# Performance work log

Hardware: AMD Instinct MI355X
Metric: run time of the kernel (lower is better)

Reference implementation:

```python
"""One post-norm DeepNorm hybrid decoder layer with parallel head groups.

The mixing width is split into two head groups that read the same input x:
  group A: causal sliding-window (128) grouped-query attention with learned
           per-head attention sinks, computed in banded 128-query blocks;
  group B: DSA-style sparse attention. A lightweight indexer scores every
           causal key, I[t,s] = sum_h w[t,h] * relu(q_idx[t,h] . k_idx[s]).
           Each query keeps the top min(256, L/4) keys, gathers them and
           attends to them with shared-key/value (MQA) attention.
Each group's output is multiplied by a SiLU gate path of the group's width.
The gated outputs are concatenated and passed through one output projection.
The layer output is LayerNorm(alpha * x + y).

Inputs:
  x          (BATCH, SEQ, D_MODEL) float32
  positions  (BATCH, SEQ) int32
  per-layer parameters, each stacked over DEPTH.
Output:      (BATCH, SEQ, D_MODEL)
"""
import jax, jax.numpy as jnp
from jax import lax
import numpy as np

D_MODEL = 1024
BATCH = 2
SEQ = 8192
DEPTH = 1

HEAD_DIM = 64
D_MIX = D_MODEL
SWA_WIDTH = D_MIX // 2
SWA_Q_HEADS = SWA_WIDTH // HEAD_DIM
SWA_KV_HEADS = 2
SWA_GROUP = SWA_Q_HEADS // SWA_KV_HEADS
DSA_WIDTH = D_MIX - SWA_WIDTH
DSA_Q_HEADS = DSA_WIDTH // HEAD_DIM
IDX_HEADS = 4
IDX_DIM = 64
WINDOW = 128
BLOCK = 128
TOPK_MAX = 256
ROPE_THETA = 10000.0
LN_EPS = 1e-5
ALPHA = (2.0 * DEPTH) ** 0.25
BETA = (8.0 * DEPTH) ** -0.25
COLUMN_SIZES = (
    SWA_Q_HEADS * HEAD_DIM,
    SWA_KV_HEADS * HEAD_DIM,
    SWA_KV_HEADS * HEAD_DIM,
    SWA_WIDTH,
    DSA_Q_HEADS * HEAD_DIM,
    HEAD_DIM,
    HEAD_DIM,
    DSA_WIDTH,
    IDX_HEADS * IDX_DIM,
    IDX_DIM,
    IDX_HEADS,
)
VALUE_COLUMNS = (2, 6)
N_COLS = sum(COLUMN_SIZES)


def rope(x, pos):
    d = x.shape[-1]
    inv = ROPE_THETA ** (-jnp.arange(0, d, 2, dtype=jnp.float32) / d)
    ang = pos.astype(jnp.float32)[:, :, None, None] * inv
    cos, sin = jnp.cos(ang), jnp.sin(ang)
    x1, x2 = jnp.split(x.astype(jnp.float32), 2, axis=-1)
    return jnp.concatenate([x1 * cos - x2 * sin, x2 * cos + x1 * sin], axis=-1).astype(x.dtype)


def layer_norm(x, g, b):
    xf = x.astype(jnp.float32)
    mu = jnp.mean(xf, axis=-1, keepdims=True)
    var = jnp.mean(jnp.square(xf - mu), axis=-1, keepdims=True)
    y = (xf - mu) * lax.rsqrt(var + LN_EPS) * g.astype(jnp.float32) + b.astype(jnp.float32)
    return y.astype(x.dtype)


def sliding_window_sink_attention(q, k, v, sinks):
    b, s, _, d = q.shape
    nb = s // BLOCK
    qb = q.reshape(b, nb, BLOCK, SWA_KV_HEADS, SWA_GROUP, d)

    def with_prev(t):
        t = t.reshape(b, nb, BLOCK, SWA_KV_HEADS, d)
        prev = jnp.pad(t[:, :-1], ((0, 0), (1, 0), (0, 0), (0, 0), (0, 0)))
        return jnp.concatenate([prev, t], axis=2)

    kk, vv = with_prev(k), with_prev(v)
    logits = jnp.einsum('bnqgrd,bnkgd->bngrqk', qb, kk).astype(jnp.float32) * (d ** -0.5)
    blk = jnp.arange(nb)[:, None, None]
    qpos = blk * BLOCK + jnp.arange(BLOCK)[None, :, None]
    kpos = (blk - 1) * BLOCK + jnp.arange(2 * BLOCK)[None, None, :]
    rel = qpos - kpos
    mask = (rel >= 0) & (rel < WINDOW) & (kpos >= 0)
    logits = jnp.where(mask[None, :, None, None], logits, -jnp.inf)
    sink = jnp.broadcast_to(
        sinks.astype(jnp.float32).reshape(SWA_KV_HEADS, SWA_GROUP)[None, None, :, :, None, None],
        logits.shape[:-1] + (1,))
    probs = jax.nn.softmax(jnp.concatenate([logits, sink], axis=-1), axis=-1)[..., :-1]
    out = jnp.einsum('bngrqk,bnkgd->bnqgrd', probs.astype(v.dtype), vv)
    return out.reshape(b, s, SWA_Q_HEADS * d)


def dsa_sparse_attention(q, k, v, q_idx, k_idx, w_idx):
    b, s, h, d = q.shape
    n_sel = min(TOPK_MAX, s // 4)
    nb = s // BLOCK
    key_pos = jnp.arange(s)

    def to_blocks(t):
        return jnp.moveaxis(t.reshape((b, nb, BLOCK) + t.shape[2:]), 1, 0)

    def one_block(args):
        qb, qib, wb, tpos = args
        rel = jax.nn.relu(jnp.einsum('bqhd,bsd->bqhs', qib, k_idx).astype(jnp.float32))
        score = jnp.einsum('bqhs,bqh->bqs', rel, wb.astype(jnp.float32))
        causal = key_pos[None, :] <= tpos[:, None]
        score = jnp.where(causal[None], score, -jnp.inf)
        _, idx = lax.top_k(score, n_sel)
        k_sel = jax.vmap(lambda kk, ii: kk[ii])(k, idx)
        v_sel = jax.vmap(lambda vv, ii: vv[ii])(v, idx)
        logits = jnp.einsum('bqhd,bqkd->bhqk', qb, k_sel).astype(jnp.float32) * (d ** -0.5)
        valid = idx <= tpos[None, :, None]
        logits = jnp.where(valid[:, None], logits, -jnp.inf)
        p = jax.nn.softmax(logits, axis=-1).astype(v.dtype)
        return jnp.einsum('bhqk,bqkd->bqhd', p, v_sel)

    qpos = jnp.arange(s).reshape(nb, BLOCK)
    out = lax.map(one_block, (to_blocks(q), to_blocks(q_idx), to_blocks(w_idx), qpos))
    return jnp.moveaxis(out, 0, 1).reshape(b, s, h * d)


def hybrid_layer(x, positions, w_in, b_in, sinks, w_out, b_out, ln_gain, ln_bias):
    b, s, _ = x.shape
    hcat = jnp.einsum('bsd,dc->bsc', x, w_in) + b_in
    splits = np.cumsum(COLUMN_SIZES)[:-1].tolist()
    aq, ak, av, ag, bq, bk, bv, bg, iq, ik, iw = jnp.split(hcat, splits, axis=-1)
    aq = rope(aq.reshape(b, s, SWA_Q_HEADS, HEAD_DIM), positions)
    ak = rope(ak.reshape(b, s, SWA_KV_HEADS, HEAD_DIM), positions)
    av = av.reshape(b, s, SWA_KV_HEADS, HEAD_DIM)
    a_out = sliding_window_sink_attention(aq, ak, av, sinks) * jax.nn.silu(ag)
    bq = rope(bq.reshape(b, s, DSA_Q_HEADS, HEAD_DIM), positions)
    bk = rope(bk.reshape(b, s, 1, HEAD_DIM), positions)[:, :, 0]
    iq = rope(iq.reshape(b, s, IDX_HEADS, IDX_DIM), positions)
    ik = rope(ik.reshape(b, s, 1, IDX_DIM), positions)[:, :, 0]
    iw = iw * (IDX_HEADS ** -0.5 * IDX_DIM ** -0.5)
    b_mix = dsa_sparse_attention(bq, bk, bv, iq, ik, iw) * jax.nn.silu(bg)
    y = jnp.einsum('bsc,cd->bsd', jnp.concatenate([a_out, b_mix], axis=-1), w_out) + b_out
    return layer_norm(ALPHA * x + y, ln_gain, ln_bias)


def setup_inputs(seed: int = 0) -> dict:
    key = jax.random.key(seed)
    ks = jax.random.split(key, 9)
    x = jax.random.normal(ks[0], (BATCH, SEQ, D_MODEL), jnp.float32)
    positions = jnp.broadcast_to(jnp.arange(SEQ, dtype=jnp.int32), (BATCH, SEQ))
    col_scale = jnp.concatenate([
        jnp.full((n,), BETA if i in VALUE_COLUMNS else 1.0, jnp.float32)
        for i, n in enumerate(COLUMN_SIZES)])
    w_in = jax.random.normal(ks[1], (DEPTH, D_MODEL, N_COLS), jnp.float32) * (D_MODEL ** -0.5) * col_scale
    b_in = 0.02 * jax.random.normal(ks[2], (DEPTH, N_COLS), jnp.float32)
    swa_sinks = jax.random.normal(ks[3], (DEPTH, SWA_Q_HEADS), jnp.float32)
    w_out = jax.random.normal(ks[4], (DEPTH, D_MIX, D_MODEL), jnp.float32) * (D_MIX ** -0.5) * BETA
    b_out = 0.02 * jax.random.normal(ks[5], (DEPTH, D_MODEL), jnp.float32)
    ln_gain = 1.0 + 0.02 * jax.random.normal(ks[6], (DEPTH, D_MODEL), jnp.float32)
    ln_bias = 0.02 * jax.random.normal(ks[7], (DEPTH, D_MODEL), jnp.float32)
    return {"x": x, "positions": positions, "w_in": w_in, "b_in": b_in,
            "swa_sinks": swa_sinks, "w_out": w_out, "b_out": b_out,
            "ln_gain": ln_gain, "ln_bias": ln_bias}


def reference(x, positions, w_in, b_in, swa_sinks, w_out, b_out, ln_gain, ln_bias):
    h = x
    for layer in range(DEPTH):
        h = hybrid_layer(h, positions, w_in[layer], b_in[layer], swa_sinks[layer],
                         w_out[layer], b_out[layer], ln_gain[layer], ln_bias[layer])
    return h
```

## Files before the change

### kernel.hip

```cpp
#include <hip/hip_runtime.h>
#include <hip/hip_cooperative_groups.h>
#include <cstdio>
#include <cstdint>
namespace cg = cooperative_groups;
namespace pg8 {
#define PG8_LAS __attribute__((address_space(3)))
typedef unsigned short bf16_t;
typedef short bf16x8 __attribute__((ext_vector_type(8)));
typedef float f32x4 __attribute__((ext_vector_type(4)));
typedef unsigned u32x4 __attribute__((ext_vector_type(4)));
constexpr int BM = 256, BK = 64, HALF = 128, HTB = HALF * BK * 2  , STAGE_BYTES = 8 * HTB, NXCD = 8, WGM = 8;

__host__ __device__ __forceinline__ int lds_byte(int r, int c) { const int st = (r >> 4) * 2 + (c >> 5), rr = r & 15, cc = c & 31, ob = rr * 64 + cc * 2; return st * 1024 + (ob ^ (((ob >> 9) & 1) << 5)); }
__host__ __device__ __forceinline__ void stage_rc(int b, int& R, int& C) { const int st = b / 1024, sb = b % 1024, swz = sb ^ (((sb >> 9) & 1) << 5); R = (st >> 1) * 16 + swz / 64; C = (st & 1) * 32 + (swz % 64) / 2; }
__host__ __device__ __forceinline__ int perm32(int rho) { const int n = rho >> 4, i = rho & 15; return 8 * (i >> 2) + 4 * n + (i & 3); }

struct Unit { int pm, pn; };
struct Gemm { const bf16_t* A; const bf16_t* Bt; int M, N, K; };

struct StaticOrder {
    int nM, nN, nwg, G, c;
    __host__ __device__ void init(int M, int N, int G_, int c_) { nM = M / BM; nN = N / BM; nwg = nM * nN; G = G_; c = c_; }
    __host__ __device__ bool next(int i, Unit& u) const {
        const long L = (long)i * G + c; if (L >= nwg) return false;
// ... 93 lines not shown
            PG8_BAR; PG8_WAIT_L(0); PG8_MMA(1, 0, At, B0); PG8_BAR; PG8_SCHED;
            PG8_STAGE(PG8_SB(1, 1), b3 + hstep, voffB);
            PG8_WAIT_V(6); PG8_BAR; PG8_MMA(1, 1, At, B1); PG8_BAR;
            }
        }
        if constexpr (ALIGN_EPI) { if (wr == 0) PG8_BAR; }
        if constexpr (!Epi::AFTER_DRAIN) { E(acc, cur, wr, wc, fr, fq); S.done(cur); }
        if (!has_next) break;
#pragma unroll
        for (int a = 0; a < 2; ++a)
#pragma unroll
            for (int b = 0; b < 2; ++b)
#pragma unroll
                for (int m = 0; m < 4; ++m)
#pragma unroll
                    for (int n = 0; n < 2; ++n) acc[a][b][m][n] = (f32x4){0.f, 0.f, 0.f, 0.f};
        cur = nxt; cA = nA; cB = nB; ++ui;
        if constexpr (ALIGN_EPI) { if (wr == 1) PG8_BAR; }
    }
    PG8_WAIT_V(0);
    if constexpr (!ALIGN_EPI) { if (wr == 0) PG8_BAR; }
    PG8_BAR;
    if constexpr (Epi::AFTER_DRAIN) { E.fused(acc, cur, wr, wc, fr, fq, lds, wid, lane); S.done(cur); }
#undef PG8_SA
#undef PG8_SB
#undef PG8_STAGE
#undef PG8_LDA
#undef PG8_LDB
#undef PG8_MMA
#undef PG8_WAIT_V
#undef PG8_WAIT_L
#undef PG8_BAR
#undef PG8_SCHED
}
}
#define LAS __attribute__((address_space(3)))
typedef unsigned short bf16_t;
typedef short bf16x8 __attribute__((ext_vector_type(8)));
typedef short s16x4 __attribute__((ext_vector_type(4)));
typedef float f32x4 __attribute__((ext_vector_type(4)));
typedef float f32x2 __attribute__((ext_vector_type(2)));
typedef float f32x16 __attribute__((ext_vector_type(16)));
typedef unsigned u32x4 __attribute__((ext_vector_type(4)));
typedef unsigned u32x2 __attribute__((ext_vector_type(2)));
using pg8::cvt_pk_bf16;

constexpr int SEQ = 8192, NB = 2, M = NB * SEQ, DM = 1024, NCOL = 2756, NPAD = 2816, HP = 2752;
constexpr int C_AQ = 0, C_AK = 512, C_AV = 640, C_AG = 768, C_BQ = 1280, C_BK = 1792, C_BV = 1856, C_BG = 1920, C_IQ = 2432, C_IK = 2688, C_IW = 2752;
constexpr float LOG2E = 1.4426950408889634f, QSCALE = 0.125f * LOG2E, LN_EPS = 1e-5f;
constexpr float ALPHA = 1.189207115002721f;
constexpr size_t MiB = 1u << 20;
constexpr size_t WS_CTL = 0, WS_BTIN = 2 * MiB, WS_BTOUT = 8 * MiB, WS_CS = 10 * MiB, WS_IW = 14 * MiB, WS_NSEL = 15 * MiB, WS_SEL = 16 * MiB,
                 WS_XN = 24 * MiB, WS_H = 56 * MiB, WS_MIX = 142 * MiB, WS_YPRE = 174 * MiB, WS_END = 238 * MiB;
constexpr int LDS_BYTES = 160768;
constexpr int NTHREADS = 512, NWAVES = 8;
#define MFMA32(a, b, c) __builtin_amdgcn_mfma_f32_32x32x16_bf16((a), (b), (c), 0, 0, 0)
#define LDSWAIT() asm volatile("s_waitcnt lgkmcnt(0)" ::: "memory")

__device__ __forceinline__ int crow(int i, int h) { return (i & 3) + 8 * (i >> 2) + 4 * h; }
__device__ __forceinline__ int swap45(int c) { return (c & ~48) | ((c & 16) << 1) | ((c & 32) >> 1); }
__device__ __forceinline__ float bf2f(unsigned short b) { return __uint_as_float((unsigned)b << 16); }
__device__ __forceinline__ bf16x8 ldg16(const bf16_t* p) { return *(const bf16x8*)p; }
__device__ __forceinline__ bf16x8 pack8(const f32x16& x, int s) {
  u32x4 p; p.x = cvt_pk_bf16(x[8 * s + 0], x[8 * s + 1]); p.y = cvt_pk_bf16(x[8 * s + 2], x[8 * s + 3]); p.z = cvt_pk_bf16(x[8 * s + 4], x[8 * s + 5]); p.w = cvt_pk_bf16(x[8 * s + 6], x[8 * s + 7]);
  return __builtin_bit_cast(bf16x8, p);
}
__device__ __forceinline__ float relu1(float x) { return __builtin_amdgcn_fmed3f(x, 0.f, __builtin_inff()); }
__device__ __forceinline__ s16x4 tr_read(LAS unsigned char* p) { return __builtin_amdgcn_ds_read_tr16_b64_v4i16((LAS s16x4*)p); }

struct Args { const float* x; const int* pos; const float* w_in; const float* b_in; const float* sinks; const float* w_out; const float* b_out; const float* ln_g; const float* ln_b;
              float* out; unsigned char* ws; };

__device__ __forceinline__ void p0_transpose_item(const float* W, int N, bf16_t* WT, bool perm, LAS float* scr, int item, int nblk, int lane) {
  const int kb = item / nblk, nb = item % nblk, k0 = 64 * kb, n0 = 32 * nb;
  const int nn = n0 + (lane & 31);
#pragma unroll 8
  for (int i = 0; i < 32; ++i) { const int kk = 2 * i + (lane >> 5); scr[kk * 33 + (lane & 31)] = nn < N ? W[(size_t)(k0 + kk) * N + nn] : 0.f; }
  LDSWAIT();
  const int c = lane & 7;
#pragma unroll
  for (int j = 0; j < 4; ++j) { const int n = (lane >> 3) + 8 * j; const LAS float* s = scr + (8 * c) * 33 + n;
    u32x4 o; o.x = cvt_pk_bf16(s[0 * 33], s[1 * 33]); o.y = cvt_pk_bf16(s[2 * 33], s[3 * 33]); o.z = cvt_pk_bf16(s[4 * 33], s[5 * 33]); o.w = cvt_pk_bf16(s[6 * 33], s[7 * 33]);
    const int grow = perm ? swap45(n0 + n) : (n0 + n);
    *(u32x4*)(WT + (size_t)grow * 1024 + k0 + 8 * c) = o; }
  LDSWAIT();
}
__device__ __forceinline__ void p0_prologue(const Args& a, LAS unsigned char* lds) {
  const int tid = threadIdx.x, lane = tid & 63, wid = tid >> 6;
  const int gw = blockIdx.x * NWAVES + wid, NGW = gridDim.x * NWAVES;
  LAS float* scr = (LAS float*)(lds + wid * 16384);
  bf16_t* BTIN = (bf16_t*)(a.ws + WS_BTIN); bf16_t* BTOUT = (bf16_t*)(a.ws + WS_BTOUT);
  constexpr int NBI = NPAD / 32, I_IN = 16 * NBI, I_OUT = 16 * 32;
  for (int it = gw; it < I_IN + I_OUT; it += NGW) {
    if (it < I_IN) p0_transpose_item(a.w_in, NCOL, BTIN, true, scr, it, NBI, lane);
    else p0_transpose_item(a.w_out, DM, BTOUT, false, scr, it - I_IN, 32, lane);
  }
  const int gt = blockIdx.x * NTHREADS + tid, NGT = gridDim.x * NTHREADS;
  bf16_t* XN = (bf16_t*)(a.ws + WS_XN);
  for (int i = gt; i < M * DM / 8; i += NGT) {
    const f32x4 v0 = *(const f32x4*)(a.x + (size_t)i * 8), v1 = *(const f32x4*)(a.x + (size_t)i * 8 + 4);
    u32x4 o; o.x = cvt_pk_bf16(v0[0], v0[1]); o.y = cvt_pk_bf16(v0[2], v0[3]); o.z = cvt_pk_bf16(v1[0], v1[1]); o.w = cvt_pk_bf16(v1[2], v1[3]);
    *(u32x4*)(XN + (size_t)i * 8) = o;
  }
  f32x2* CS = (f32x2*)(a.ws + WS_CS);
  for (int i = gt; i < M * 32; i += NGT) {
    const int row = i >> 5, j = i & 31;
    const float inv = exp2f(-(float)j * (13.287712379549449f / 32.0f));
// ... 97 lines not shown
#pragma unroll
  for (int tl = 0; tl < 5; ++tl)
#pragma unroll
    for (int i = 0; i < 16; ++i) {
      const int rel = r + 128 - 32 * tl - crow(i, h), key = t0 + r - rel;
      const bool valid = rel >= 0 && rel < 128 && key >= 0;
      S[tl][i] = valid ? S[tl][i] : -INFINITY;
      mx = fmaxf(mx, S[tl][i]);
    }
  mx = fmaxf(mx, __shfl_xor(mx, 32));
  float sum = 0.f;
#pragma unroll
  for (int tl = 0; tl < 5; ++tl)
#pragma unroll
    for (int i = 0; i < 16; ++i) { const float p = __builtin_amdgcn_exp2f(S[tl][i] - mx); S[tl][i] = p; sum += p; }
  sum += __shfl_xor(sum, 32);
  sum += __builtin_amdgcn_exp2f(sk - mx);
  const float rs = 1.0f / sum;
  f32x16 O[2];
#pragma unroll
  for (int dt = 0; dt < 2; ++dt)
#pragma unroll
    for (int i = 0; i < 16; ++i) O[dt][i] = 0.f;
  const int i16 = lane & 15, q4 = i16 >> 2, p4 = i16 & 3, g16 = (lane >> 4) & 1;
  LAS unsigned char* vb = lds + (32 * sub + 4 * h + q4) * 128 + (16 * g16 + 4 * p4) * 2;
#pragma unroll
  for (int tl = 0; tl < 5; ++tl)
#pragma unroll
    for (int s = 0; s < 2; ++s) {
      const bf16x8 P = pack8(S[tl], s);
#pragma unroll
      for (int dt = 0; dt < 2; ++dt) {
        LAS unsigned char* p = vb + (32 * tl + 16 * s) * 128 + dt * 64;
        const s16x4 lo = tr_read(p), hi = tr_read(p + 8 * 128);
        const bf16x8 A2 = __builtin_shufflevector(lo, hi, 0, 1, 2, 3, 4, 5, 6, 7);
        O[dt] = MFMA32(A2, P, O[dt]);
      }
    }
  const size_t row = rowbase + t0 + r;
#pragma unroll
  for (int dt = 0; dt < 2; ++dt)
#pragma unroll
    for (int g4 = 0; g4 < 4; ++g4) {
      const int d = 32 * dt + 8 * g4 + 4 * h;
      const u32x2 gt = *(const u32x2*)(H + row * HP + C_AG + hq * 64 + d);
      const float o0 = O[dt][4 * g4 + 0] * rs * __uint_as_float(gt.x << 16), o1 = O[dt][4 * g4 + 1] * rs * __uint_as_float(gt.x & 0xffff0000u);
      const float o2 = O[dt][4 * g4 + 2] * rs * __uint_as_float(gt.y << 16), o3 = O[dt][4 * g4 + 3] * rs * __uint_as_float(gt.y & 0xffff0000u);
      u32x2 w; w.x = cvt_pk_bf16(o0, o1); w.y = cvt_pk_bf16(o2, o3);
      *(u32x2*)(MIX + row * DM + hq * 64 + d) = w;
    }
  __syncthreads();
}

constexpr int LC = 960, L_SCR = 32 * LC * 4, L_CNT = L_SCR + 8 * 4608, L_TAU = L_CNT + 128, L_WL = L_TAU + 128, L_UNIT = L_WL + 512, L_BAR = L_UNIT + 64;
static_assert(L_BAR + 64 <= LDS_BYTES, "LDS map");
__device__ __forceinline__ void radix_pass2(LAS unsigned* L, unsigned n, LAS unsigned* hist, int shift_hi, unsigned& prefix, unsigned& mask, unsigned& kk, unsigned& kept, int lane) {
#pragma unroll 1
  for (int p = 0; p < 2; ++p) {
    const int shift = shift_hi - 8 * p;
    *(LAS u32x4*)(hist + 4 * lane) = (u32x4){0u, 0u, 0u, 0u};
    LDSWAIT();
    for (unsigned i = 4u * lane; i < n; i += 256u) {
      const u32x4 e4 = *(LAS u32x4*)(L + i);
#pragma unroll
      for (int j = 0; j < 4; ++j) { const unsigned e = e4[j]; if (i + j < n && (e & mask) == prefix) __hip_atomic_fetch_add(hist + ((e >> shift) & 255u), 1u, __ATOMIC_RELAXED, __HIP_MEMORY_SCOPE_WORKGROUP); }
    }
    LDSWAIT();
    const u32x4 hb = *(LAS u32x4*)(hist + 4 * lane);
    const unsigned s4 = hb.x + hb.y + hb.z + hb.w;
    unsigned incl = s4;
#pragma unroll
    for (int o = 1; o < 64; o <<= 1) { const unsigned t = __shfl_down(incl, o); if (lane + o < 64) incl += t; }
    unsigned run = incl - s4;
    bool found = false; unsigned Bl = 0u, abl = 0u, bcl = 0u;
#pragma unroll
    for (int bb = 3; bb >= 0; --bb) { const unsigned c = hb[bb]; if (!found && run < kk && run + c >= kk) { found = true; Bl = 4u * lane + bb; abl = run; bcl = c; } run += c; }
    const unsigned long long fm = __ballot(found);
    const int src = __ffsll((long long)fm) - 1;
    const unsigned B = (unsigned)__builtin_amdgcn_readlane((int)Bl, src), above = (unsigned)__builtin_amdgcn_readlane((int)abl, src), bc = (unsigned)__builtin_amdgcn_readlane((int)bcl, src);
    prefix |= B << shift; mask |= 255u << shift;
    kept = (256u - kk) + above + bc;
    kk -= above;
  }
}
__device__ __forceinline__ unsigned compact_ge(LAS unsigned* L, unsigned n, unsigned prefix, int lane) {
  unsigned off = 0u;
  for (unsigned base = 0; base < n; base += 64) {
    const unsigned i = base + lane; const unsigned e = (i < n) ? L[i] : 0u; const bool keep = (i < n) && (e >= prefix);
    const unsigned long long km = __ballot(keep);
    const unsigned pos = off + (unsigned)__popcll(km & ((1ull << lane) - 1ull));
    if (keep) L[pos] = e;
    off += (unsigned)__popcll(km);
  }
  LDSWAIT();
  return off;
}
__device__ __forceinline__ void select_compact(LAS unsigned* L, unsigned n, LAS unsigned* hist, unsigned limit, LAS unsigned* cntp, LAS float* taup, int lane) {
  unsigned prefix = 0u, mask = 0u, kk = 256u, kept = n;
  radix_pass2(L, n, hist, 24, prefix, mask, kk, kept, lane);
  unsigned n1 = compact_ge(L, n, prefix, lane);
  if (n1 > limit) {
    radix_pass2(L, n1, hist, 8, prefix, mask, kk, kept, lane);
    n1 = compact_ge(L, n1, prefix, lane);
  }
  if (lane == 0) {
    const unsigned p19 = prefix & 0xffffe000u;
    const unsigned fb = (p19 & 0x80000000u) ? (p19 ^ 0x80000000u) : ~p19;
    *cntp = n1; *taup = p19 ? __uint_as_float(fb) : -INFINITY;
  }
  LDSWAIT();
}

__device__ __forceinline__ void indexer_unit(LAS unsigned char* lds, int u, const bf16_t* H, const float* IW, unsigned short* SEL, int* NSEL) {
  const int tid = threadIdx.x, lane = tid & 63, wid = __builtin_amdgcn_readfirstlane(tid >> 6), r = lane & 31, h = lane >> 5;
  const int b = u & 1, qblk = 255 - (u >> 1);
  LAS unsigned* lists = (LAS unsigned*)lds;
  LAS float* scr = (LAS float*)(lds + L_SCR + wid * 4608);
  LAS unsigned* hist = (LAS unsigned*)(lds + L_SCR + wid * 4608);
  LAS unsigned* cnt = (LAS unsigned*)(lds + L_CNT);
  LAS float* tau = (LAS float*)(lds + L_TAU);
  LAS float* wl = (LAS float*)(lds + L_WL);
  const int q0 = qblk * 32; const size_t rowbase = (size_t)b * SEQ;
  if (tid < 32) { cnt[tid] = 0u; tau[tid] = -INFINITY; *(LAS f32x4*)(wl + tid * 4) = *(const f32x4*)(IW + (rowbase + q0 + tid) * 4); }
  bf16x8 Aq[4][4];
#pragma unroll
  for (int rt = 0; rt < 4; ++rt)
#pragma unroll
    for (int ks = 0; ks < 4; ++ks) Aq[rt][ks] = ldg16(H + (rowbase + q0 + 8 * rt + (r >> 2)) * HP + C_IQ + (r & 3) * 64 + 16 * ks + 8 * h);
  __syncthreads();
  const int nch = (q0 + 32 + 255) >> 8;
  float mytau = -INFINITY; const int myq = lane & 31, mykh = lane >> 5;
  bf16x8 Bk[4];
#pragma unroll
  for (int ks = 0; ks < 4; ++ks) Bk[ks] = ldg16(H + (rowbase + wid * 32 + r) * HP + C_IK + 16 * ks + 8 * h);
#define IDX_SCORE(c_) do { const int kt0_ = (c_) * 256 + wid * 32; \
    if (kt0_ <= q0 + 31) { \
      _Pragma("unroll") for (int rt = 0; rt < 4; ++rt) { \
        f32x16 acc; \
        _Pragma("unroll") for (int i = 0; i < 16; ++i) acc[i] = 0.f; \
        _Pragma("unroll") for (int ks = 0; ks < 4; ++ks) acc = MFMA32(Aq[rt][ks], Bk[ks], acc); \
        _Pragma("unroll") for (int g = 0; g < 4; ++g) { \
          const int ql = 8 * rt + 2 * g + h; \
          const f32x4 w = *(LAS f32x4*)(wl + ql * 4); \
          float s = w[0] * relu1(acc[4 * g]); \
          s = __builtin_fmaf(w[1], relu1(acc[4 * g + 1]), s); s = __builtin_fmaf(w[2], relu1(acc[4 * g + 2]), s); s = __builtin_fmaf(w[3], relu1(acc[4 * g + 3]), s); \
          scr[ql * 36 + r] = s; } } } } while (0)
  IDX_SCORE(0);
  for (int c = 0; c < nch; ++c) {
    const int kt0 = c * 256 + wid * 32;
    if (c + 1 < nch) {
#pragma unroll
      for (int ks = 0; ks < 4; ++ks) Bk[ks] = ldg16(H + (rowbase + kt0 + 256 + r) * HP + C_IK + 16 * ks + 8 * h);
    }
    if (kt0 <= q0 + 31) {
      LDSWAIT();
      f32x4 e[4];
#pragma unroll
      for (int i = 0; i < 4; ++i) e[i] = *(LAS f32x4*)(scr + myq * 36 + mykh * 16 + 4 * i);
      unsigned m = 0u;
#pragma unroll
      for (int i = 0; i < 4; ++i)
#pragma unroll
        for (int j = 0; j < 4; ++j) asm volatile("v_cmp_ge_f32 vcc, %1, %2\n\tv_addc_co_u32 %0, vcc, %0, %0, vcc" : "+v"(m) : "v"(e[i][j]), "v"(mytau) : "vcc");
      int nv = q0 + myq - (kt0 + 16 * mykh) + 1; nv = nv < 0 ? 0 : (nv > 16 ? 16 : nv);
      m &= (0xffffu << (16 - nv)) & 0xffffu;
      const unsigned np = (unsigned)__popc(m);
      unsigned pos = 0u;
      if (np) pos = __hip_atomic_fetch_add(cnt + myq, np, __ATOMIC_RELAXED, __HIP_MEMORY_SCOPE_WORKGROUP);
      LAS unsigned* lp = lists + myq * LC;
      while (m) {
        const int bb = 31 - __clz((int)m); m ^= 1u << bb;
        const int j = 15 - bb;
        const float sv = scr[myq * 36 + mykh * 16 + j];
        unsigned ub = __float_as_uint(sv); ub = (ub & 0x7fffffffu) ? ub : 0u;
        const unsigned ord = ub ^ ((unsigned)((int)ub >> 31) | 0x80000000u);
        lp[pos] = (ord & 0xffffe000u) | (unsigned)(8191 - (kt0 + 16 * mykh + j)); ++pos;
      }
    }
    __syncthreads();
    const bool last = (c == nch - 1);
    for (int qq = wid; qq < 32; qq += 8) {
      const unsigned n = cnt[qq];
      if (last ? (n > 256u) : (n > (unsigned)(LC - 256))) select_compact(lists + qq * LC, n, hist, last ? 256u : 384u, cnt + qq, tau + qq, lane);
    }
    if (!last) IDX_SCORE(c + 1);
    __syncthreads();
    mytau = tau[myq];
  }
#undef IDX_SCORE
  for (int qq = wid; qq < 32; qq += 8) {
    const unsigned n = cnt[qq]; const size_t row = rowbase + q0 + qq;
#pragma unroll
    for (int i = 0; i < 4; ++i) { const int sl = lane + 64 * i; SEL[row * 256 + sl] = (unsigned)sl < n ? (unsigned short)(8191u - (lists[qq * LC + sl] & 0x1fffu)) : (unsigned short)0; }
    if (lane == 0) NSEL[row] = (int)n;
  }
  __syncthreads();
}

__device__ __forceinline__ void sparse_attn_phase(LAS unsigned char* lds, const bf16_t* H, const unsigned short* SEL, const int* NSEL, bf16_t* MIX) {
  const int tid = threadIdx.x, lane = tid & 63, wid = __builtin_amdgcn_readfirstlane(tid >> 6), r = lane & 31, h = lane >> 5;
  const int gw = blockIdx.x * NWAVES + wid, NGW = gridDim.x * NWAVES;
  LAS unsigned char* vbuf = lds + wid * 16384;
  LAS unsigned char* selb = lds + 131072 + wid * 1024;
  const int i16 = lane & 15, q4 = i16 >> 2, p4 = i16 & 3, g16 = (lane >> 4) & 1;
  const unsigned troff = (4 * h + q4) * 128 + (16 * g16 + 4 * p4) * 2;
  const int hk_off = C_BK + 8 * h, hv_off = C_BV + (lane & 7) * 8;
#define SP_LOAD(A, V, tl, qi) do { \
    const int kidx_ = (int)*(LAS unsigned short*)(selb + (qi) * 512 + 2 * (32 * (tl) + r)); \
    _Pragma("unroll") for (int ks = 0; ks < 4; ++ks) A[ks] = ldg16(H + ((rowbase + kidx_) * HP + hk_off + 16 * ks)); \
    _Pragma("unroll") for (int i = 0; i < 4; ++i) { const int kiv_ = (int)*(LAS unsigned short*)(selb + (qi) * 512 + 2 * (32 * (tl) + (lane >> 3) + 8 * i)); \
      V[i] = *(const u32x4*)(H + ((rowbase + kiv_) * HP + hv_off)); } } while (0)
#define SP_COMPUTE(A, V, tl, qi, Bq, O, mx, sum, n) do { \
    LAS unsigned char* vb = vbuf + (qi) * 8192 + ((tl) & 1) * 4096; \
    f32x16 S; \
    _Pragma("unroll") for (int i = 0; i < 16; ++i) S[i] = 0.f; \
    _Pragma("unroll") for (int ks = 0; ks < 4; ++ks) S = MFMA32(A[ks], Bq[ks], S); \
    _Pragma("unroll") for (int i = 0; i < 4; ++i) *(LAS u32x4*)(vb + ((lane >> 3) + 8 * i) * 128 + (lane & 7) * 16) = V[i]; \
    float tm = -INFINITY; \
    _Pragma("unroll") for (int i = 0; i < 16; ++i) { const bool valid = 32 * (tl) + crow(i, h) < n; S[i] = valid ? S[i] : -INFINITY; tm = fmaxf(tm, S[i]); } \
    tm = fmaxf(tm, __shfl_xor(tm, 32)); \
    const float mn = fmaxf(mx, tm), corr = exp2f(mx - mn); \
    mx = mn; \
    float ps = 0.f; \
    _Pragma("unroll") for (int i = 0; i < 16; ++i) { const float p = exp2f(S[i] - mn); S[i] = p; ps += p; } \
    sum = sum * corr + ps; \
    _Pragma("unroll") for (int dt = 0; dt < 2; ++dt) _Pragma("unroll") for (int i = 0; i < 16; ++i) O[dt][i] *= corr; \
    LDSWAIT(); \
    _Pragma("unroll") for (int s = 0; s < 2; ++s) { \
      const bf16x8 P = pack8(S, s); \
      _Pragma("unroll") for (int dt = 0; dt < 2; ++dt) { \
        LAS unsigned char* p = vb + troff + (16 * s) * 128 + dt * 64; \
        const s16x4 lo = tr_read(p), hi = tr_read(p + 8 * 128); \
        const bf16x8 A2 = __builtin_shufflevector(lo, hi, 0, 1, 2, 3, 4, 5, 6, 7); \
        O[dt] = MFMA32(A2, P, O[dt]); } } } while (0)
#define SP_STORE(row, O, sum) do { \
    const float tot_ = sum + __shfl_xor(sum, 32); const float rs = 1.0f / tot_; \
    if (r < 8) { \
      _Pragma("unroll") for (int dt = 0; dt < 2; ++dt) _Pragma("unroll") for (int g4 = 0; g4 < 4; ++g4) { \
          const int d = 32 * dt + 8 * g4 + 4 * h; \
          const u32x2 gt = *(const u32x2*)(H + (size_t)(row) * HP + C_BG + r * 64 + d); \
          const float o0 = O[dt][4 * g4 + 0] * rs * __uint_as_float(gt.x << 16), o1 = O[dt][4 * g4 + 1] * rs * __uint_as_float(gt.x & 0xffff0000u); \
          const float o2 = O[dt][4 * g4 + 2] * rs * __uint_as_float(gt.y << 16), o3 = O[dt][4 * g4 + 3] * rs * __uint_as_float(gt.y & 0xffff0000u); \
          u32x2 w; w.x = cvt_pk_bf16(o0, o1); w.y = cvt_pk_bf16(o2, o3); \
          *(u32x2*)(MIX + (size_t)(row) * DM + 512 + r * 64 + d) = w; } } } while (0)
  for (int pr = gw; pr < M / 2; pr += NGW) {
    const int row0 = 2 * pr, row1 = row0 + 1;
    const int rowbase = (row0 >> 13) * SEQ;
    const int n0 = __builtin_amdgcn_readfirstlane(NSEL[row0]), n1 = __builtin_amdgcn_readfirstlane(NSEL[row1]);
    *(LAS u32x2*)(selb + lane * 8) = *(const u32x2*)(SEL + (size_t)row0 * 256 + lane * 4);
    *(LAS u32x2*)(selb + 512 + lane * 8) = *(const u32x2*)(SEL + (size_t)row1 * 256 + lane * 4);
    bf16x8 Bq0[4], Bq1[4];
#pragma unroll
    for (int ks = 0; ks < 4; ++ks) {
      bf16x8 v0 = ldg16(H + (size_t)row0 * HP + C_BQ + (r & 7) * 64 + 16 * ks + 8 * h), v1 = ldg16(H + (size_t)row1 * HP + C_BQ + (r & 7) * 64 + 16 * ks + 8 * h);
      if (r >= 8) { v0 = (bf16x8){0, 0, 0, 0, 0, 0, 0, 0}; v1 = v0; }
      Bq0[ks] = v0; Bq1[ks] = v1; }
    f32x16 O0[2], O1[2];
#pragma unroll
    for (int dt = 0; dt < 2; ++dt)
#pragma unroll
      for (int i = 0; i < 16; ++i) { O0[dt][i] = 0.f; O1[dt][i] = 0.f; }
    float mx0 = -INFINITY, sum0 = 0.f, mx1 = -INFINITY, sum1 = 0.f;
    LDSWAIT();
    bf16x8 A0[4], A1[4]; u32x4 V0[4], V1[4];
    SP_LOAD(A0, V0, 0, 0);
#pragma unroll 1
    for (int tl = 0; tl < 8; ++tl) {
      SP_LOAD(A1, V1, tl, 1);
      SP_COMPUTE(A0, V0, tl, 0, Bq0, O0, mx0, sum0, n0);
      const int tn = tl < 7 ? tl + 1 : 7;
      SP_LOAD(A0, V0, tn, 0);
      SP_COMPUTE(A1, V1, tl, 1, Bq1, O1, mx1, sum1, n1);
    }
    SP_STORE(row0, O0, sum0);
    SP_STORE(row1, O1, sum1);
    LDSWAIT();
  }
#undef SP_LOAD
#undef SP_COMPUTE
#undef SP_STORE
}

__device__ __forceinline__ float wave_sum(float v) {
#pragma unroll
  for (int o = 1; o < 64; o <<= 1) v += __shfl_xor(v, o);
  return v;
}
__device__ __forceinline__ void ln_phase(const float* Y, const float* g, const float* bta, float* out) {
  const int tid = threadIdx.x, lane = tid & 63, wid = tid >> 6;
  const int gw = blockIdx.x * NWAVES + wid, NGW = gridDim.x * NWAVES;
  f32x4 gv[4], bv[4];
#pragma unroll
  for (int j = 0; j < 4; ++j) { gv[j] = *(const f32x4*)(g + 4 * lane + 256 * j); bv[j] = *(const f32x4*)(bta + 4 * lane + 256 * j); }
  for (int row = gw; row < M; row += NGW) {
    const f32x4* yr = (const f32x4*)(Y + (size_t)row * DM) + lane;
    f32x4 v[4]; float s = 0.f;
#pragma unroll
    for (int j = 0; j < 4; ++j) { v[j] = yr[64 * j]; s += (v[j][0] + v[j][1]) + (v[j][2] + v[j][3]); }
    const float mean = wave_sum(s) * (1.f / DM); float s2 = 0.f;
#pragma unroll
    for (int j = 0; j < 4; ++j) { v[j] = v[j] - mean; s2 += (v[j][0] * v[j][0] + v[j][1] * v[j][1]) + (v[j][2] * v[j][2] + v[j][3] * v[j][3]); }
    const float rstd = 1.f / sqrtf(wave_sum(s2) * (1.f / DM) + LN_EPS);
    f32x4* o = (f32x4*)(out + (size_t)row * DM) + lane;
// ... 161 lines not shown
```

Measured before the change: 711.8 us.

## Replace streaming candidate lists with three-pass histogram top-k selection in indexer

The indexer's top-k selection no longer streams candidate keys into per-query LDS lists with repeated radix compaction. It now runs three scoring passes: an 11-bit coarse histogram per query, a refinement histogram within the threshold bin, and a final pass that builds above/tie bitmasks. The selected indices are then emitted in key order from those bitmasks. This removes list management and compaction but recomputes the indexer MFMA scores three times. It also masks unused SEL entries when loading and lowers the LDS footprint.

```diff
diff --git a/kernel.hip b/kernel.hip
--- a/kernel.hip
+++ b/kernel.hip
@@ -169,7 +169,7 @@
 constexpr size_t MiB = 1u << 20;
 constexpr size_t WS_CTL = 0, WS_BTIN = 2 * MiB, WS_BTOUT = 8 * MiB, WS_CS = 10 * MiB, WS_IW = 14 * MiB, WS_NSEL = 15 * MiB, WS_SEL = 16 * MiB,
                  WS_XN = 24 * MiB, WS_H = 56 * MiB, WS_MIX = 142 * MiB, WS_YPRE = 174 * MiB, WS_END = 238 * MiB;
-constexpr int LDS_BYTES = 160768;
+constexpr int LDS_BYTES = 147456;
 constexpr int NTHREADS = 512, NWAVES = 8;
 #define MFMA32(a, b, c) __builtin_amdgcn_mfma_f32_32x32x16_bf16((a), (b), (c), 0, 0, 0)
 #define LDSWAIT() asm volatile("s_waitcnt lgkmcnt(0)" ::: "memory")
@@ -373,76 +373,43 @@
   __syncthreads();
 }
 
-constexpr int LC = 960, L_SCR = 32 * LC * 4, L_CNT = L_SCR + 8 * 4608, L_TAU = L_CNT + 128, L_WL = L_TAU + 128, L_UNIT = L_WL + 512, L_BAR = L_UNIT + 64;
-static_assert(L_BAR + 64 <= LDS_BYTES, "LDS map");
-__device__ __forceinline__ void radix_pass2(LAS unsigned* L, unsigned n, LAS unsigned* hist, int shift_hi, unsigned& prefix, unsigned& mask, unsigned& kk, unsigned& kept, int lane) {
-#pragma unroll 1
-  for (int p = 0; p < 2; ++p) {
-    const int shift = shift_hi - 8 * p;
-    *(LAS u32x4*)(hist + 4 * lane) = (u32x4){0u, 0u, 0u, 0u};
-    LDSWAIT();
-    for (unsigned i = 4u * lane; i < n; i += 256u) {
-      const u32x4 e4 = *(LAS u32x4*)(L + i);
-#pragma unroll
-      for (int j = 0; j < 4; ++j) { const unsigned e = e4[j]; if (i + j < n && (e & mask) == prefix) __hip_atomic_fetch_add(hist + ((e >> shift) & 255u), 1u, __ATOMIC_RELAXED, __HIP_MEMORY_SCOPE_WORKGROUP); }
-    }
-    LDSWAIT();
-    const u32x4 hb = *(LAS u32x4*)(hist + 4 * lane);
-    const unsigned s4 = hb.x + hb.y + hb.z + hb.w;
-    unsigned incl = s4;
-#pragma unroll
-    for (int o = 1; o < 64; o <<= 1) { const unsigned t = __shfl_down(incl, o); if (lane + o < 64) incl += t; }
-    unsigned run = incl - s4;
-    bool found = false; unsigned Bl = 0u, abl = 0u, bcl = 0u;
-#pragma unroll
-    for (int bb = 3; bb >= 0; --bb) { const unsigned c = hb[bb]; if (!found && run < kk && run + c >= kk) { found = true; Bl = 4u * lane + bb; abl = run; bcl = c; } run += c; }
-    const unsigned long long fm = __ballot(found);
-    const int src = __ffsll((long long)fm) - 1;
-    const unsigned B = (unsigned)__builtin_amdgcn_readlane((int)Bl, src), above = (unsigned)__builtin_amdgcn_readlane((int)abl, src), bc = (unsigned)__builtin_amdgcn_readlane((int)bcl, src);
-    prefix |= B << shift; mask |= 255u << shift;
-    kept = (256u - kk) + above + bc;
-    kk -= above;
-  }
-}
-__device__ __forceinline__ unsigned compact_ge(LAS unsigned* L, unsigned n, unsigned prefix, int lane) {
-  unsigned off = 0u;
-  for (unsigned base = 0; base < n; base += 64) {
-    const unsigned i = base + lane; const unsigned e = (i < n) ? L[i] : 0u; const bool keep = (i < n) && (e >= prefix);
-    const unsigned long long km = __ballot(keep);
-    const unsigned pos = off + (unsigned)__popcll(km & ((1ull << lane) - 1ull));
-    if (keep) L[pos] = e;
-    off += (unsigned)__popcll(km);
-  }
-  LDSWAIT();
-  return off;
-}
-__device__ __forceinline__ void select_compact(LAS unsigned* L, unsigned n, LAS unsigned* hist, unsigned limit, LAS unsigned* cntp, LAS float* taup, int lane) {
-  unsigned prefix = 0u, mask = 0u, kk = 256u, kept = n;
-  radix_pass2(L, n, hist, 24, prefix, mask, kk, kept, lane);
-  unsigned n1 = compact_ge(L, n, prefix, lane);
-  if (n1 > limit) {
-    radix_pass2(L, n1, hist, 8, prefix, mask, kk, kept, lane);
-    n1 = compact_ge(L, n1, prefix, lane);
-  }
-  if (lane == 0) {
-    const unsigned p19 = prefix & 0xffffe000u;
-    const unsigned fb = (p19 & 0x80000000u) ? (p19 ^ 0x80000000u) : ~p19;
-    *cntp = n1; *taup = p19 ? __uint_as_float(fb) : -INFINITY;
-  }
-  LDSWAIT();
+constexpr int IH_H2 = 0, IH_BMA = 16384, IH_BMT = 49152, IH_SCR = 81920, IH_WL = 131072, IH_TC = 131584, IH_KK = 131712, IH_TLO = 131840, IH_TUP = 131968, IH_M = 132096;
+constexpr int L_UNIT = LDS_BYTES - 256, L_BAR = LDS_BYTES - 128;
+static_assert(IH_SCR + 8 * 4608 <= IH_WL && IH_M + 128 <= L_UNIT && 131072 + 8 * 1024 <= L_UNIT, "LDS map");
+__device__ __forceinline__ unsigned okey(float s) { unsigned ub = __float_as_uint(s); ub = (ub & 0x7fffffffu) ? ub : 0u; return ub ^ ((unsigned)((int)ub >> 31) | 0x80000000u); }
+__device__ __forceinline__ float okey_inv(unsigned k) { return __uint_as_float((k & 0x80000000u) ? (k ^ 0x80000000u) : ~k); }
+template <int NW_>
+__device__ __forceinline__ void hist_find(const unsigned (&w)[NW_], unsigned kk, int lane, unsigned& bin, unsigned& above, unsigned& total) {
+  unsigned s = 0u;
+#pragma unroll
+  for (int i = 0; i < NW_; ++i) s += (w[i] & 0xffffu) + (w[i] >> 16);
+  unsigned incl = s;
+#pragma unroll
+  for (int o = 1; o < 64; o <<= 1) { const unsigned t = __shfl_down(incl, o); if (lane + o < 64) incl += t; }
+  total = (unsigned)__builtin_amdgcn_readfirstlane((int)incl);
+  unsigned run = incl - s; bool found = false; unsigned bl = 0u, al = 0u;
+#pragma unroll
+  for (int i = NW_ - 1; i >= 0; --i) {
+    const unsigned chi = w[i] >> 16, clo = w[i] & 0xffffu;
+    if (!found && run < kk && run + chi >= kk) { found = true; bl = (unsigned)(2 * NW_) * lane + 2 * i + 1; al = run; } run += chi;
+    if (!found && run < kk && run + clo >= kk) { found = true; bl = (unsigned)(2 * NW_) * lane + 2 * i; al = run; } run += clo;
+  }
+  const unsigned long long fm = __ballot(found);
+  const int src = fm ? (__ffsll((long long)fm) - 1) : 0;
+  bin = (unsigned)__builtin_amdgcn_readlane((int)bl, src); above = (unsigned)__builtin_amdgcn_readlane((int)al, src);
 }
 
 __device__ __forceinline__ void indexer_unit(LAS unsigned char* lds, int u, const bf16_t* H, const float* IW, unsigned short* SEL, int* NSEL) {
   const int tid = threadIdx.x, lane = tid & 63, wid = __builtin_amdgcn_readfirstlane(tid >> 6), r = lane & 31, h = lane >> 5;
   const int b = u & 1, qblk = 255 - (u >> 1);
-  LAS unsigned* lists = (LAS unsigned*)lds;
-  LAS float* scr = (LAS float*)(lds + L_SCR + wid * 4608);
-  LAS unsigned* hist = (LAS unsigned*)(lds + L_SCR + wid * 4608);
-  LAS unsigned* cnt = (LAS unsigned*)(lds + L_CNT);
-  LAS float* tau = (LAS float*)(lds + L_TAU);
-  LAS float* wl = (LAS float*)(lds + L_WL);
+  LAS float* scr = (LAS float*)(lds + IH_SCR + wid * 4608);
+  LAS float* wl = (LAS float*)(lds + IH_WL);
+  LAS unsigned* TC = (LAS unsigned*)(lds + IH_TC); LAS unsigned* KK = (LAS unsigned*)(lds + IH_KK); LAS unsigned* MM = (LAS unsigned*)(lds + IH_M);
+  LAS float* TLO = (LAS float*)(lds + IH_TLO); LAS float* TUP = (LAS float*)(lds + IH_TUP);
   const int q0 = qblk * 32; const size_t rowbase = (size_t)b * SEQ;
-  if (tid < 32) { cnt[tid] = 0u; tau[tid] = -INFINITY; *(LAS f32x4*)(wl + tid * 4) = *(const f32x4*)(IW + (rowbase + q0 + tid) * 4); }
+#pragma unroll
+  for (int i = 0; i < 16; ++i) *(LAS u32x4*)(lds + (i * NTHREADS + tid) * 16) = (u32x4){0u, 0u, 0u, 0u};
+  if (tid < 32) *(LAS f32x4*)(wl + tid * 4) = *(const f32x4*)(IW + (rowbase + q0 + tid) * 4);
   bf16x8 Aq[4][4];
 #pragma unroll
   for (int rt = 0; rt < 4; ++rt)
@@ -450,71 +417,118 @@
     for (int ks = 0; ks < 4; ++ks) Aq[rt][ks] = ldg16(H + (rowbase + q0 + 8 * rt + (r >> 2)) * HP + C_IQ + (r & 3) * 64 + 16 * ks + 8 * h);
   __syncthreads();
   const int nch = (q0 + 32 + 255) >> 8;
-  float mytau = -INFINITY; const int myq = lane & 31, mykh = lane >> 5;
-  bf16x8 Bk[4];
-#pragma unroll
-  for (int ks = 0; ks < 4; ++ks) Bk[ks] = ldg16(H + (rowbase + wid * 32 + r) * HP + C_IK + 16 * ks + 8 * h);
-#define IDX_SCORE(c_) do { const int kt0_ = (c_) * 256 + wid * 32; \
-    if (kt0_ <= q0 + 31) { \
-      _Pragma("unroll") for (int rt = 0; rt < 4; ++rt) { \
-        f32x16 acc; \
-        _Pragma("unroll") for (int i = 0; i < 16; ++i) acc[i] = 0.f; \
-        _Pragma("unroll") for (int ks = 0; ks < 4; ++ks) acc = MFMA32(Aq[rt][ks], Bk[ks], acc); \
-        _Pragma("unroll") for (int g = 0; g < 4; ++g) { \
-          const int ql = 8 * rt + 2 * g + h; \
-          const f32x4 w = *(LAS f32x4*)(wl + ql * 4); \
-          float s = w[0] * relu1(acc[4 * g]); \
-          s = __builtin_fmaf(w[1], relu1(acc[4 * g + 1]), s); s = __builtin_fmaf(w[2], relu1(acc[4 * g + 2]), s); s = __builtin_fmaf(w[3], relu1(acc[4 * g + 3]), s); \
-          scr[ql * 36 + r] = s; } } } } while (0)
-  IDX_SCORE(0);
-  for (int c = 0; c < nch; ++c) {
-    const int kt0 = c * 256 + wid * 32;
-    if (c + 1 < nch) {
-#pragma unroll
-      for (int ks = 0; ks < 4; ++ks) Bk[ks] = ldg16(H + (rowbase + kt0 + 256 + r) * HP + C_IK + 16 * ks + 8 * h);
-    }
-    if (kt0 <= q0 + 31) {
-      LDSWAIT();
-      f32x4 e[4];
-#pragma unroll
-      for (int i = 0; i < 4; ++i) e[i] = *(LAS f32x4*)(scr + myq * 36 + mykh * 16 + 4 * i);
-      unsigned m = 0u;
-#pragma unroll
-      for (int i = 0; i < 4; ++i)
-#pragma unroll
-        for (int j = 0; j < 4; ++j) asm volatile("v_cmp_ge_f32 vcc, %1, %2\n\tv_addc_co_u32 %0, vcc, %0, %0, vcc" : "+v"(m) : "v"(e[i][j]), "v"(mytau) : "vcc");
-      int nv = q0 + myq - (kt0 + 16 * mykh) + 1; nv = nv < 0 ? 0 : (nv > 16 ? 16 : nv);
-      m &= (0xffffu << (16 - nv)) & 0xffffu;
-      const unsigned np = (unsigned)__popc(m);
-      unsigned pos = 0u;
-      if (np) pos = __hip_atomic_fetch_add(cnt + myq, np, __ATOMIC_RELAXED, __HIP_MEMORY_SCOPE_WORKGROUP);
-      LAS unsigned* lp = lists + myq * LC;
-      while (m) {
-        const int bb = 31 - __clz((int)m); m ^= 1u << bb;
-        const int j = 15 - bb;
-        const float sv = scr[myq * 36 + mykh * 16 + j];
-        unsigned ub = __float_as_uint(sv); ub = (ub & 0x7fffffffu) ? ub : 0u;
-        const unsigned ord = ub ^ ((unsigned)((int)ub >> 31) | 0x80000000u);
-        lp[pos] = (ord & 0xffffe000u) | (unsigned)(8191 - (kt0 + 16 * mykh + j)); ++pos;
-      }
-    }
-    __syncthreads();
-    const bool last = (c == nch - 1);
-    for (int qq = wid; qq < 32; qq += 8) {
-      const unsigned n = cnt[qq];
-      if (last ? (n > 256u) : (n > (unsigned)(LC - 256))) select_compact(lists + qq * LC, n, hist, last ? 256u : 384u, cnt + qq, tau + qq, lane);
-    }
-    if (!last) IDX_SCORE(c + 1);
-    __syncthreads();
-    mytau = tau[myq];
-  }
-#undef IDX_SCORE
+#define IDX_PASS(ACTION, AFTER_TILE) do { \
+    bf16x8 Bk[4]; \
+    _Pragma("unroll") for (int ks = 0; ks < 4; ++ks) Bk[ks] = ldg16(H + (rowbase + wid * 32 + r) * HP + C_IK + 16 * ks + 8 * h); \
+    for (int c = 0; c < nch; ++c) { \
+      const int kt0 = c * 256 + wid * 32; \
+      bf16x8 Bn[4]; \
+      _Pragma("unroll") for (int ks = 0; ks < 4; ++ks) Bn[ks] = Bk[ks]; \
+      if (c + 1 < nch) { _Pragma("unroll") for (int ks = 0; ks < 4; ++ks) Bn[ks] = ldg16(H + (rowbase + kt0 + 256 + r) * HP + C_IK + 16 * ks + 8 * h); } \
+      if (kt0 <= q0 + 31) { \
+        const int key = kt0 + r; \
+        _Pragma("unroll") for (int rt = 0; rt < 4; ++rt) { \
+          f32x16 acc; \
+          _Pragma("unroll") for (int i = 0; i < 16; ++i) acc[i] = 0.f; \
+          _Pragma("unroll") for (int ks = 0; ks < 4; ++ks) acc = MFMA32(Aq[rt][ks], Bk[ks], acc); \
+          _Pragma("unroll") for (int g = 0; g < 4; ++g) { \
+            const int ql = 8 * rt + 2 * g + h; \
+            const f32x4 w = *(LAS f32x4*)(wl + ql * 4); \
+            float s = w[0] * relu1(acc[4 * g]); \
+            s = __builtin_fmaf(w[1], relu1(acc[4 * g + 1]), s); s = __builtin_fmaf(w[2], relu1(acc[4 * g + 2]), s); s = __builtin_fmaf(w[3], relu1(acc[4 * g + 3]), s); \
+            ACTION } } \
+        AFTER_TILE } \
+      _Pragma("unroll") for (int ks = 0; ks < 4; ++ks) Bk[ks] = Bn[ks]; } } while (0)
+
+#define ACT1 { const unsigned cb = okey(s) >> 21; if (key <= q0 + ql) __hip_atomic_fetch_add((LAS unsigned*)(lds + ql * 4096) + (cb >> 1), 1u << ((cb & 1u) * 16u), __ATOMIC_RELAXED, __HIP_MEMORY_SCOPE_WORKGROUP); }
+  IDX_PASS(ACT1, ;);
+#undef ACT1
+  __syncthreads();
   for (int qq = wid; qq < 32; qq += 8) {
-    const unsigned n = cnt[qq]; const size_t row = rowbase + q0 + qq;
-#pragma unroll
-    for (int i = 0; i < 4; ++i) { const int sl = lane + 64 * i; SEL[row * 256 + sl] = (unsigned)sl < n ? (unsigned short)(8191u - (lists[qq * LC + sl] & 0x1fffu)) : (unsigned short)0; }
-    if (lane == 0) NSEL[row] = (int)n;
-  }
+    unsigned w[16];
+#pragma unroll
+    for (int i = 0; i < 4; ++i) { const u32x4 t = *(LAS u32x4*)(lds + qq * 4096 + lane * 64 + i * 16); w[4 * i] = t.x; w[4 * i + 1] = t.y; w[4 * i + 2] = t.z; w[4 * i + 3] = t.w; }
+    unsigned bin, above, total; hist_find<16>(w, 256u, lane, bin, above, total);
+    if (lane == 0) { if (total <= 256u) { TC[qq] = 0xffffffffu; KK[qq] = 0u; } else { TC[qq] = bin; KK[qq] = 256u - above; } }
+  }
+  __syncthreads();
+#pragma unroll
+  for (int i = 0; i < 10; ++i) *(LAS u32x4*)(lds + (i * NTHREADS + tid) * 16) = (u32x4){0u, 0u, 0u, 0u};
+  unsigned tcs[4][4];
+#pragma unroll
+  for (int rt = 0; rt < 4; ++rt)
+#pragma unroll
+    for (int g = 0; g < 4; ++g) tcs[rt][g] = TC[8 * rt + 2 * g + h];
+  __syncthreads();
+#define ACT2 { const unsigned k = okey(s); if (key <= q0 + ql && (k >> 21) == tcs[rt][g]) { const unsigned sb = (k >> 13) & 255u; \
+      __hip_atomic_fetch_add((LAS unsigned*)(lds + IH_H2 + ql * 512) + (sb >> 1), 1u << ((sb & 1u) * 16u), __ATOMIC_RELAXED, __HIP_MEMORY_SCOPE_WORKGROUP); } }
+  IDX_PASS(ACT2, ;);
+#undef ACT2
+  __syncthreads();
+  for (int qq = wid; qq < 32; qq += 8) {
+    const unsigned tc = TC[qq], kk = KK[qq];
+    if (tc == 0xffffffffu) { if (lane == 0) { TLO[qq] = -INFINITY; TUP[qq] = -INFINITY; MM[qq] = 0u; } }
+    else {
+      unsigned w[2]; { const u32x2 t = *(LAS u32x2*)(lds + IH_H2 + qq * 512 + lane * 8); w[0] = t.x; w[1] = t.y; }
+      unsigned bin, above, total; hist_find<2>(w, kk, lane, bin, above, total);
+      const unsigned t19 = (tc << 8) | bin;
+      if (lane == 0) { TLO[qq] = okey_inv(t19 << 13); TUP[qq] = okey_inv((t19 << 13) | 0x1fffu); MM[qq] = kk - above; }
+    }
+  }
+  __syncthreads();
+  {
+    const int myq = lane & 31, mykh = lane >> 5;
+    const float tlo = TLO[myq], tup = TUP[myq];
+    LAS unsigned short* bma = (LAS unsigned short*)(lds + IH_BMA + myq * 1024);
+    LAS unsigned short* bmt = (LAS unsigned short*)(lds + IH_BMT + myq * 1024);
+#define ACT3 { scr[ql * 36 + r] = s; }
+#define AFT3 { LDSWAIT(); \
+      f32x4 e[4]; \
+      _Pragma("unroll") for (int i = 0; i < 4; ++i) e[i] = *(LAS f32x4*)(scr + myq * 36 + mykh * 16 + 4 * i); \
+      unsigned mg = 0u, me = 0u; \
+      _Pragma("unroll") for (int i = 3; i >= 0; --i) _Pragma("unroll") for (int j = 3; j >= 0; --j) { \
+        asm volatile("v_cmp_gt_f32 vcc, %1, %2\n\tv_addc_co_u32 %0, vcc, %0, %0, vcc" : "+v"(mg) : "v"(e[i][j]), "v"(tup) : "vcc"); \
+        asm volatile("v_cmp_ge_f32 vcc, %1, %2\n\tv_addc_co_u32 %0, vcc, %0, %0, vcc" : "+v"(me) : "v"(e[i][j]), "v"(tlo) : "vcc"); } \
+      int nv = q0 + myq - (kt0 + 16 * mykh) + 1; nv = nv < 0 ? 0 : (nv > 16 ? 16 : nv); \
+      const unsigned vm = (1u << nv) - 1u; \
+      mg &= vm; me &= vm & ~mg; \
+      const int hw = (kt0 >> 4) + mykh; \
+      bma[hw] = (unsigned short)mg; bmt[hw] = (unsigned short)me; \
+      LDSWAIT(); }
+    IDX_PASS(ACT3, AFT3);
+#undef ACT3
+#undef AFT3
+  }
+  __syncthreads();
+  for (int qq = wid; qq < 32; qq += 8) {
+    const size_t row = rowbase + q0 + qq; const unsigned m = MM[qq];
+    const u32x4 av = *(LAS u32x4*)(lds + IH_BMA + qq * 1024 + lane * 16), tv = *(LAS u32x4*)(lds + IH_BMT + qq * 1024 + lane * 16);
+    unsigned tw[4] = {tv.x, tv.y, tv.z, tv.w}; const unsigned aw[4] = {av.x, av.y, av.z, av.w};
+    const unsigned tcl = (unsigned)(__popc(tw[0]) + __popc(tw[1]) + __popc(tw[2]) + __popc(tw[3]));
+    unsigned tincl = tcl;
+#pragma unroll
+    for (int o = 1; o < 64; o <<= 1) { const unsigned t = __shfl_up(tincl, o); if (lane >= o) tincl += t; }
+    unsigned run = tincl - tcl;
+#pragma unroll
+    for (int i = 0; i < 4; ++i) {
+      const unsigned c = (unsigned)__popc(tw[i]);
+      if (run >= m) tw[i] = 0u;
+      else if (run + c > m) { const unsigned need = m - run; while ((unsigned)__popc(tw[i]) > need) tw[i] &= ~(1u << (31 - __clz((int)tw[i]))); }
+      run += c;
+    }
+    unsigned sw[4]; unsigned scl = 0u;
+#pragma unroll
+    for (int i = 0; i < 4; ++i) { sw[i] = aw[i] | tw[i]; scl += (unsigned)__popc(sw[i]); }
+    unsigned sincl = scl;
+#pragma unroll
+    for (int o = 1; o < 64; o <<= 1) { const unsigned t = __shfl_up(sincl, o); if (lane >= o) sincl += t; }
+    unsigned pos = sincl - scl;
+    const unsigned total = (unsigned)__builtin_amdgcn_readlane((int)sincl, 63);
+#pragma unroll
+    for (int i = 0; i < 4; ++i) { unsigned x = sw[i]; while (x) { const int bb = __ffs((int)x) - 1; x &= x - 1u; if (pos < 256u) SEL[row * 256 + pos] = (unsigned short)(lane * 128 + i * 32 + bb); ++pos; } }
+    if (lane == 0) NSEL[row] = (int)(total > 256u ? 256u : total);
+  }
+#undef IDX_PASS
   __syncthreads();
 }
 
@@ -568,8 +582,11 @@
     const int row0 = 2 * pr, row1 = row0 + 1;
     const int rowbase = (row0 >> 13) * SEQ;
     const int n0 = __builtin_amdgcn_readfirstlane(NSEL[row0]), n1 = __builtin_amdgcn_readfirstlane(NSEL[row1]);
-    *(LAS u32x2*)(selb + lane * 8) = *(const u32x2*)(SEL + (size_t)row0 * 256 + lane * 4);
-    *(LAS u32x2*)(selb + 512 + lane * 8) = *(const u32x2*)(SEL + (size_t)row1 * 256 + lane * 4);
+    { u32x2 s0 = *(const u32x2*)(SEL + (size_t)row0 * 256 + lane * 4), s1 = *(const u32x2*)(SEL + (size_t)row1 * 256 + lane * 4);
+      const int sl = 4 * lane;
+      s0.x &= (sl + 1 < n0 ? 0xffffffffu : (sl < n0 ? 0xffffu : 0u)); s0.y &= (sl + 3 < n0 ? 0xffffffffu : (sl + 2 < n0 ? 0xffffu : 0u));
+      s1.x &= (sl + 1 < n1 ? 0xffffffffu : (sl < n1 ? 0xffffu : 0u)); s1.y &= (sl + 3 < n1 ? 0xffffffffu : (sl + 2 < n1 ? 0xffffu : 0u));
+      *(LAS u32x2*)(selb + lane * 8) = s0; *(LAS u32x2*)(selb + 512 + lane * 8) = s1; }
     bf16x8 Bq0[4], Bq1[4];
 #pragma unroll
     for (int ks = 0; ks < 4; ++ks) {
```

Measured after the change: 696.5 us. 1.02x faster.
